# Kernel optimization log

Measured on AMD Instinct MI355X. Metric: run time of the kernel, lower is better.

## Reference

```python
"""Hybrid conditioned decoder trunk: 4 interleaved layers (FoX forgetting attention / chunked causal gMLP),
each followed by a causal depthwise-conv gated FFN; adaLN conditioning on every sub-layer; final RMSNorm.

Inputs:  x (BATCH, SEQ, D_MODEL) float32, c (BATCH, D_MODEL) float32, plus parameters.
Output:  (BATCH, SEQ, D_MODEL)
"""
import jax, jax.numpy as jnp
from jax import lax

D_MODEL = 2048
BATCH = 8
SEQ = 4096
DEPTH = 4

N_MIXERS = 2
N_A = (DEPTH + 1) // 2
N_B = DEPTH // 2
HEAD_DIM = 128
N_HEADS = D_MODEL // HEAD_DIM
Q_BLOCK = 128
CHUNK = 128
D_GM = D_MODEL
GM_GROUP = 128
N_GM_GROUPS = D_GM // GM_GROUP
D_FF = 5504
CONV_W = 3
EPS = 1e-6


def rms_norm(x, g):
    xf = x.astype(jnp.float32)
    y = xf * lax.rsqrt(jnp.mean(xf * xf, axis=-1, keepdims=True) + EPS)
    return (y * g.astype(jnp.float32)).astype(x.dtype)


def modulate(h, shift, scale):
    return h * (1 + scale[:, None, :]) + shift[:, None, :]


def fox_attention(h, w_in, b_f, w_o):
    """Forgetting attention: softmax(q k^T / sqrt(d) + F_t - F_s) v, F = cumsum(log sigmoid(forget logits))."""
    B, S, D = h.shape
    proj = h @ w_in
    q = proj[..., :D].reshape(B, S, N_HEADS, HEAD_DIM).transpose(0, 2, 1, 3)
    k = proj[..., D:2 * D].reshape(B, S, N_HEADS, HEAD_DIM).transpose(0, 2, 1, 3)
    v = proj[..., 2 * D:3 * D].reshape(B, S, N_HEADS, HEAD_DIM).transpose(0, 2, 1, 3)
    f_logit = (proj[..., 3 * D:] + b_f).astype(jnp.float32)
    log_f = jax.nn.log_sigmoid(f_logit)
    F = jnp.cumsum(log_f, axis=1).transpose(0, 2, 1)
    scale = HEAD_DIM ** -0.5
    outs = []
    for i in range(S // Q_BLOCK):
        lo, hi = i * Q_BLOCK, (i + 1) * Q_BLOCK
        qb = q[:, :, lo:hi]
        kb = k[:, :, :hi]
        vb = v[:, :, :hi]
        s = jnp.einsum('bhqd,bhkd->bhqk', qb, kb).astype(jnp.float32) * scale
        s = s + F[:, :, lo:hi, None] - F[:, :, None, :hi]
        q_pos = lo + jnp.arange(Q_BLOCK)
        k_pos = jnp.arange(hi)
        mask = k_pos[None, :] <= q_pos[:, None]
        s = jnp.where(mask, s, -jnp.inf)
        p = jax.nn.softmax(s, axis=-1).astype(v.dtype)
        outs.append(jnp.einsum('bhqk,bhkd->bhqd', p, vb))
    o = jnp.concatenate(outs, axis=2)
    o = o.transpose(0, 2, 1, 3).reshape(B, S, D)
    return o @ w_o


def chunked_gmlp(h, w_in, v_g, w_s, b_s, w_o):
    """gMLP spatial gating within 128-position chunks: u * (W_s v + b), W_s causal lower-triangular per group."""
    B, S, _ = h.shape
    z = jax.nn.gelu(h @ w_in)
    u, v = z[..., :D_GM], z[..., D_GM:]
    v = rms_norm(v, v_g)
    vc = v.reshape(B, S // CHUNK, CHUNK, N_GM_GROUPS, GM_GROUP)
    causal = jnp.tril(jnp.ones((CHUNK, CHUNK), dtype=w_s.dtype))
    w = w_s * causal[None]
    sv = jnp.einsum('gts,bnsgd->bntgd', w, vc)
    sv = sv + b_s.T[None, None, :, :, None]
    gated = u * sv.reshape(B, S, D_GM)
    return gated @ w_o


def conv_ffn(h, w_in, conv_w, conv_b, w_out):
    """Gated MLP with causal depthwise conv (width 3) between up-projection and activation."""
    a = h @ w_in
    S = a.shape[1]
    ap = jnp.pad(a, ((0, 0), (CONV_W - 1, 0), (0, 0)))
    a = (conv_w[0] * ap[:, 0:S] + conv_w[1] * ap[:, 1:S + 1]
         + conv_w[2] * ap[:, 2:S + 2] + conv_b)
    gate, up = a[..., :D_FF], a[..., D_FF:]
    return (jax.nn.silu(gate) * up) @ w_out


def setup_inputs(seed: int = 0) -> dict:
    key = jax.random.key(seed)
    ks = jax.random.split(key, 24)
    f32 = jnp.float32
    nrm = lambda k, shape, s: jax.random.normal(k, shape, f32) * s
    D = D_MODEL
    return {
        "x": nrm(ks[0], (BATCH, SEQ, D), 1.0),
        "c": nrm(ks[1], (BATCH, D), 1.0),
        "mod_w": nrm(ks[2], (DEPTH, D, 6 * D), 0.5 * D ** -0.5),
        "mod_b": nrm(ks[3], (DEPTH, 6 * D), 0.02),
        "mix_norm_g": 1.0 + nrm(ks[4], (DEPTH, D), 0.02),
        "ffn_norm_g": 1.0 + nrm(ks[5], (DEPTH, D), 0.02),
        "attn_w_in": nrm(ks[6], (N_A, D, 3 * D + N_HEADS), D ** -0.5),
        "attn_b_f": jax.random.uniform(ks[7], (N_A, N_HEADS), f32, 1.0, 6.0),
        "attn_w_o": nrm(ks[8], (N_A, D, D), D ** -0.5),
        "gm_w_in": nrm(ks[9], (N_B, D, 2 * D_GM), D ** -0.5),
        "gm_v_g": 1.0 + nrm(ks[10], (N_B, D_GM), 0.02),
        "gm_w_s": nrm(ks[11], (N_B, N_GM_GROUPS, CHUNK, CHUNK), CHUNK ** -0.5),
        "gm_b_s": 1.0 + nrm(ks[12], (N_B, N_GM_GROUPS, CHUNK), 0.1),
        "gm_w_o": nrm(ks[13], (N_B, D_GM, D), D_GM ** -0.5),
        "ffn_w_in": nrm(ks[14], (DEPTH, D, 2 * D_FF), D ** -0.5),
        "ffn_conv_w": nrm(ks[15], (DEPTH, CONV_W, 2 * D_FF), CONV_W ** -0.5),
        "ffn_conv_b": nrm(ks[16], (DEPTH, 2 * D_FF), 0.02),
        "ffn_w_out": nrm(ks[17], (DEPTH, D_FF, D), D_FF ** -0.5),
        "final_g": 1.0 + nrm(ks[18], (D,), 0.02),
    }


def reference(x, c, mod_w, mod_b, mix_norm_g, ffn_norm_g, attn_w_in, attn_b_f, attn_w_o,
              gm_w_in, gm_v_g, gm_w_s, gm_b_s, gm_w_o, ffn_w_in, ffn_conv_w, ffn_conv_b,
              ffn_w_out, final_g):
    c_act = jax.nn.silu(c)
    for i in range(DEPTH):
        mod = c_act @ mod_w[i] + mod_b[i]
        sh1, sc1, g1, sh2, sc2, g2 = jnp.split(mod, 6, axis=-1)
        h = modulate(rms_norm(x, mix_norm_g[i]), sh1, sc1)
        j = i // N_MIXERS
        if i % N_MIXERS == 0:
            y = fox_attention(h, attn_w_in[j], attn_b_f[j], attn_w_o[j])
        else:
            y = chunked_gmlp(h, gm_w_in[j], gm_v_g[j], gm_w_s[j], gm_b_s[j], gm_w_o[j])
        x = x + g1[:, None, :] * y
        h = modulate(rms_norm(x, ffn_norm_g[i]), sh2, sc2)
        x = x + g2[:, None, :] * conv_ffn(h, ffn_w_in[i], ffn_conv_w[i], ffn_conv_b[i], ffn_w_out[i])
    return rms_norm(x, final_g)
```

## Files before the change

### kernel.hip

```cpp
#include <hip/hip_runtime.h>
#include <hip/hip_bf16.h>
#include <cstdio>
#include <cstdint>
__device__ __forceinline__ int ltid() { int t = (int)threadIdx.x; asm volatile("" : "+v"(t)); return t; }
namespace pg8 {
#define PG8_LAS __attribute__((address_space(3)))
typedef unsigned short bf16_t;
typedef short bf16x8 __attribute__((ext_vector_type(8)));
typedef float f32x4 __attribute__((ext_vector_type(4)));
typedef unsigned u32x4 __attribute__((ext_vector_type(4)));
constexpr int BM = 256, BK = 64, HALF = 128, HTB = HALF * BK * 2  , STAGE_BYTES = 8 * HTB, NXCD = 8, WGM = 8;

__host__ __device__ __forceinline__ int lds_byte(int r, int c) { const int st = (r >> 4) * 2 + (c >> 5), rr = r & 15, cc = c & 31, ob = rr * 64 + cc * 2; return st * 1024 + (ob ^ (((ob >> 9) & 1) << 5)); }
__host__ __device__ __forceinline__ void stage_rc(int b, int& R, int& C) { const int st = b / 1024, sb = b % 1024, swz = sb ^ (((sb >> 9) & 1) << 5); R = (st >> 1) * 16 + swz / 64; C = (st & 1) * 32 + (swz % 64) / 2; }
__host__ __device__ __forceinline__ int perm32(int rho) { const int n = rho >> 4, i = rho & 15; return 8 * (i >> 2) + 4 * n + (i & 3); }

struct Unit { int pm, pn; };
struct Gemm { const bf16_t* A; const bf16_t* Bt; int M, N, K; };

struct StaticOrder {
    int nM, nN, nwg, G, c;
    __host__ __device__ void init(int M, int N, int G_, int c_) { nM = M / BM; nN = N / BM; nwg = nM * nN; G = G_; c = c_; }
    __host__ __device__ bool next(int i, Unit& u) const {
        const long L = (long)i * G + c; if (L >= nwg) return false;
// ... 46 lines not shown
        const int tok0 = u.pm * BM, b = tok0 >> 12, s0 = (tok0 & 4095) + wr * 64 + fr;
        const int colt = u.pn * BM, t = colt >> 11, hd0 = (colt & 2047) >> 7;
        bf16_t* base = QKV + (size_t)t * tstride; const float sc = t == 0 ? qscale : 1.0f;
#pragma unroll
        for (int bj = 0; bj < 2; ++bj) { bf16_t* hb = base + ((size_t)(b * 16 + hd0 + bj) * 4096 + s0) * 128 + wc * 32 + 8 * fq;
#pragma unroll
            for (int ai = 0; ai < 2; ++ai)
#pragma unroll
                for (int m = 0; m < 4; ++m) { const f32x4 v0 = acc[ai][bj][m][0] * sc, v1 = acc[ai][bj][m][1] * sc;
                    u32x4 w; w.x = cvt_pk_bf16(v0[0], v0[1]); w.y = cvt_pk_bf16(v0[2], v0[3]); w.z = cvt_pk_bf16(v1[0], v1[1]); w.w = cvt_pk_bf16(v1[2], v1[3]);
                    *(u32x4*)(hb + (size_t)(ai * HALF + m * 16) * 128) = w; } }
    }
};
struct EpiRes {
    static constexpr bool PERM = false, AFTER_DRAIN = false;
    const float* xin; float* xout; const float* gate; int gpitch;
    __device__ __forceinline__ void operator()(const f32x4 (&acc)[2][2][4][2], const Unit& u, int wr, int wc, int fr, int fq) const {
        const int row0 = u.pm * BM + wr * 64 + fr, col0 = u.pn * BM + wc * 32 + 4 * fq, b = (u.pm * BM) >> 12;
        f32x4 gv[2][2];
#pragma unroll
        for (int bj = 0; bj < 2; ++bj)
#pragma unroll
            for (int n = 0; n < 2; ++n) gv[bj][n] = *(const f32x4*)(gate + (size_t)b * gpitch + col0 + bj * HALF + n * 16);
#pragma unroll
        for (int ai = 0; ai < 2; ++ai)
#pragma unroll
            for (int m = 0; m < 4; ++m) { const size_t off = (size_t)(row0 + ai * HALF + m * 16) * 2048 + col0;
#pragma unroll
                for (int bj = 0; bj < 2; ++bj)
#pragma unroll
                    for (int n = 0; n < 2; ++n) { const f32x4 xo = *(const f32x4*)(xin + off + bj * HALF + n * 16);
                        *(f32x4*)(xout + off + bj * HALF + n * 16) = xo + gv[bj][n] * acc[ai][bj][m][n]; }
                asm volatile("" ::: "memory"); }
    }
};
template <class Epi, class Sched, bool ALIGN_EPI = false, bool SP2 = false>
__device__ __forceinline__ void gemm_phase(PG8_LAS unsigned char* lds, const Gemm g, const Sched& S, const Epi& E) {
    const int tid = ltid(), wid = __builtin_amdgcn_readfirstlane(tid >> 6), lane = tid & 63, wr = wid >> 2, wc = wid & 3, fr = lane & 15, fq = lane >> 4;
    const int K = g.K, nt = K / BK;
    unsigned voffA[2], voffB[2];
#pragma unroll
    for (int i = 0; i < 2; ++i) { int R, C; stage_rc(tid * 16 + i * 8192, R, C); const int Rb = Epi::PERM ? ((R & ~31) + perm32(R & 31)) : R;
        voffA[i] = (unsigned)(R * K + C) * 2u; voffB[i] = (unsigned)(Rb * K + C) * 2u; }
    const size_t kstep = (size_t)(BK * 2);
    const size_t hstep = (size_t)HALF * K * 2;
    const size_t tstep = 2 * hstep;
    const unsigned ldsw = (unsigned)wid * 1024u;
    const int aoff = lds_byte(wr * 64 + fr, fq * 8), boff = lds_byte(wc * 32 + fr, fq * 8);
#define PG8_SA(b, h) (((b) * 2 + (h)) * HTB)
#define PG8_SB(b, h) ((4 + (b) * 2 + (h)) * HTB)
#define PG8_STAGE(bufoff, gbase, voff) do { _Pragma("unroll") for (int _i = 0; _i < 2; ++_i) \
        __builtin_amdgcn_global_load_lds((const unsigned*)((const char*)(gbase) + (voff)[_i]), (PG8_LAS unsigned*)(lds + (bufoff) + ldsw + _i * 8192), 16, 0, 0); } while (0)
#define PG8_LDA(dst, b, h) do { _Pragma("unroll") for (int m = 0; m < 4; ++m) _Pragma("unroll") for (int k = 0; k < 2; ++k) dst[m][k] = *(const PG8_LAS bf16x8*)(lds + PG8_SA(b, h) + aoff + m * 2048 + k * 1024); } while (0)
#define PG8_LDB(dst, b, h) do { _Pragma("unroll") for (int n = 0; n < 2; ++n) _Pragma("unroll") for (int k = 0; k < 2; ++k) dst[n][k] = *(const PG8_LAS bf16x8*)(lds + PG8_SB(b, h) + boff + n * 2048 + k * 1024); } while (0)
#define PG8_MMA(ai, bj, At, Bt) do { __builtin_amdgcn_s_setprio(1); _Pragma("unroll") for (int m = 0; m < 4; ++m) _Pragma("unroll") for (int n = 0; n < 2; ++n) _Pragma("unroll") for (int k = 0; k < 2; ++k) \
        acc[ai][bj][m][n] = __builtin_amdgcn_mfma_f32_16x16x32_bf16(Bt[n][k], At[m][k], acc[ai][bj][m][n], 0, 0, 0); __builtin_amdgcn_s_setprio(0); } while (0)
#define PG8_WAIT_V(n) asm volatile("s_waitcnt vmcnt(" #n ")" ::: "memory")
#define PG8_WAIT_L(n) asm volatile("s_waitcnt lgkmcnt(" #n ")" ::: "memory")
#define PG8_BAR __builtin_amdgcn_s_barrier()
#define PG8_SCHED __builtin_amdgcn_sched_barrier(0)
    Unit cur, nxt; int ui = 0;
    if (!S.next(0, cur)) return;
    f32x4 acc[2][2][4][2];
#pragma unroll
    for (int a = 0; a < 2; ++a)
#pragma unroll
// ... 344 lines not shown
    for (;;) {
        const bool more_pass = pass == 0 && it.qb1 != it.qb0, more_item = L + nwg < NITEMS, last = !more_pass && !more_item;
        SwaItem itn = it; int passn = pass + 1, Ln = L;
        if (!more_pass) { passn = 0; Ln = more_item ? L + nwg : L; itn = swa_decode(Ln); }
        const BlockRef<bf16, bf16> nxt = last ? cur : swa_ref<bf16, bf16>(itn, passn, Q, K, V, O, FB);
        causal_swa_block<bf16, bf16>(cur, nxt, SKV, WINDOW, lds, S);
        if (last) break;
        cur = nxt; it = itn; pass = passn; L = Ln;
    }
}
}
constexpr int DM = 2048, NBATCH = 8, SEQ = 4096, DEPTH = 4, NHEAD = 16, HDIM = 128, DFF = 5504, NFF2 = 2 * DFF, MTOK = NBATCH * SEQ;
constexpr int NQKVF = 3 * DM + NHEAD;
constexpr float EPS = 1e-6f;
constexpr int NWAVES = 8;
#ifndef MK_PER_PHASE
#define MK_PER_PHASE 0
#endif
constexpr size_t MiB = 1u << 20;
constexpr size_t WS_CTL = 0, CTL_ZERO_BYTES = 1 * MiB;
constexpr size_t WS_MOD = 1 * MiB;
constexpr size_t WS_LOGF = 3 * MiB;
constexpr size_t WS_FB = 5 * MiB;
constexpr size_t WS_VRSTD = 7 * MiB;
constexpr size_t WS_WF = 7 * MiB + 512 * 1024;
constexpr size_t WS_WQKV = 8 * MiB;
constexpr size_t WS_WO = 56 * MiB;
constexpr size_t WS_WGI = 72 * MiB;
constexpr size_t WS_WGO = 104 * MiB;
constexpr size_t WS_WF1 = 120 * MiB;
constexpr size_t WS_WF2 = 292 * MiB;
constexpr size_t WS_H = 378 * MiB;
constexpr size_t WS_R = 506 * MiB;
constexpr size_t WS_END = WS_R + 688 * MiB;
constexpr int CW_TMO = 0, CW_BAR = 4096;

constexpr int RING_OFF = 0, RING_BYTES = 131072;
constexpr int LDSCTL_OFF = 143360, MISC_OFF = LDSCTL_OFF + 320;
constexpr int LDS_BYTES = 147456;

#define GAS __attribute__((address_space(1)))
#define LAS __attribute__((address_space(3)))
typedef unsigned short bf16;
typedef unsigned v4u __attribute__((ext_vector_type(4)));
typedef unsigned v2u __attribute__((ext_vector_type(2)));
typedef float f32x4 __attribute__((ext_vector_type(4)));
typedef short bf16x8 __attribute__((ext_vector_type(8)));
typedef GAS unsigned gu32;
#define RLX_AGENT __ATOMIC_RELAXED, __HIP_MEMORY_SCOPE_AGENT
#define LDS_WAIT() asm volatile("s_waitcnt lgkmcnt(0)" ::: "memory")
#define VM_WAIT() asm volatile("s_waitcnt vmcnt(0)" ::: "memory")
__device__ __forceinline__ unsigned f2bf(float f) { unsigned u = __builtin_bit_cast(unsigned, f); return (u + 0x7fffu + ((u >> 16) & 1u)) >> 16; }
__device__ __forceinline__ unsigned pk2(float lo, float hi) { return f2bf(lo) | (f2bf(hi) << 16); }
__device__ __forceinline__ float bf2f(unsigned short b) { return __builtin_bit_cast(float, (unsigned)b << 16); }
__device__ __forceinline__ float bflo(unsigned w) { return __builtin_bit_cast(float, w << 16); }
__device__ __forceinline__ float bfhi(unsigned w) { return __builtin_bit_cast(float, w & 0xffff0000u); }
#define XB_TMO      128
#define XB_XCNT(j)  (256  + 64 * (j))
#define XB_XSUB(j)  (1280 + 64 * (j))
#define XB_XGEN(j)  (2304 + 64 * (j))
#define XB_TOP      3328
#define XB_TOPGEN   3392
#define XCD_BAR_WORDS 3456
#define XB_SPIN_CAP (1u << 18)

__device__ __forceinline__ unsigned xb_ld(unsigned* p)              { return __hip_atomic_load((GAS unsigned*)p, __ATOMIC_RELAXED, __HIP_MEMORY_SCOPE_AGENT); }
__device__ __forceinline__ unsigned xb_add(unsigned* p, unsigned v) { return __hip_atomic_fetch_add((GAS unsigned*)p, v, __ATOMIC_RELAXED, __HIP_MEMORY_SCOPE_AGENT); }
__device__ __forceinline__ unsigned xb_xcc_id() { return (unsigned)__builtin_amdgcn_s_getreg((3 << 11) | 20) & 0xFu; }
#define XB_SPIN(cond, bar) do { unsigned _sp = 0; while (cond) { __builtin_amdgcn_s_sleep(1); \
    if ((++_sp & 255u) == 0u) { if (xb_ld(&(bar)[XB_TMO])) break; if (_sp > XB_SPIN_CAP) { xb_add(&(bar)[XB_TMO], 1u); break; } } } } while (0)
// ... 106 lines not shown
                const f32x4 c0 = cp[0], c1 = cp[1];
                acc[0] += w * c0.x; acc[1] += w * c0.y; acc[2] += w * c0.z; acc[3] += w * c0.w;
                acc[4] += w * c1.x; acc[5] += w * c1.y; acc[6] += w * c1.z; acc[7] += w * c1.w;
            }
#pragma unroll
            for (int b = 0; b < 8; ++b) *(LAS f32x4*)(red + (F.wave * 8 + b) * 256 + F.lane * 4) = acc[b];
            __syncthreads();
            for (int o = F.tid; o < 2048; o += NWAVES * 64) { const int b = o >> 8, col = o & 255; float s = 0.f;
#pragma unroll
                for (int w = 0; w < 8; ++w) s += red[(w * 8 + b) * 256 + col];
                mod[((size_t)i * 8 + b) * 12288 + nbase + col] = s + F.in(IN_MODB)[i * 12288 + nbase + col]; }
            __syncthreads();
        }
    }
    LAS float* scr = (LAS float*)(F.lds + RING_OFF + F.wave * 16384);
    const int gw = F.vcu * NWAVES + F.wave, NGW = F.G * NWAVES;
    constexpr int I_QKV = 32 * 192, I_F = 32, I_O = 32 * 64, I_GI = 32 * 128, I_GO = 32 * 64, I_F1 = 32 * 344, I_F2 = 86 * 64;
    constexpr int NITEMS = 2 * (I_QKV + I_F + I_O + I_GI + I_GO) + 4 * (I_F1 + I_F2);
    bf16* Wqkv = (bf16*)((unsigned char*)F.wsg + WS_WQKV); bf16* Wf = (bf16*)((unsigned char*)F.wsg + WS_WF); bf16* Wo = (bf16*)((unsigned char*)F.wsg + WS_WO); bf16* Wgi = (bf16*)((unsigned char*)F.wsg + WS_WGI);
    bf16* Wgo = (bf16*)((unsigned char*)F.wsg + WS_WGO); bf16* Wf1 = (bf16*)((unsigned char*)F.wsg + WS_WF1); bf16* Wf2 = (bf16*)((unsigned char*)F.wsg + WS_WF2);
    for (int it = gw; it < NITEMS; it += NGW) {
        int r = it;
        if (r < 2 * I_QKV) { const int j = r / I_QKV, q = r % I_QKV, kb = q / 192, nb = q % 192;
            transpose_item(F.in(IN_AWIN) + (size_t)j * DM * NQKVF, NQKVF, DM, Wqkv + (size_t)j * 6144 * DM, 64 * kb, 32 * nb, 32 * nb, 32, scr, F.lane); continue; } r -= 2 * I_QKV;
        if (r < 2 * I_F) { const int j = r / I_F, kb = r % I_F;
            transpose_item(F.in(IN_AWIN) + (size_t)j * DM * NQKVF, NQKVF, DM, Wf + (size_t)j * 16 * DM, 64 * kb, 6144, 0, 16, scr, F.lane); continue; } r -= 2 * I_F;
        if (r < 2 * I_O) { const int j = r / I_O, q = r % I_O, kb = q / 64, nb = q % 64;
            transpose_item(F.in(IN_AWO) + (size_t)j * DM * DM, DM, DM, Wo + (size_t)j * DM * DM, 64 * kb, 32 * nb, 32 * nb, 32, scr, F.lane); continue; } r -= 2 * I_O;
        if (r < 2 * I_GI) { const int j = r / I_GI, q = r % I_GI, kb = q / 128, nb = q % 128;
            transpose_item(F.in(IN_GWIN) + (size_t)j * DM * 4096, 4096, DM, Wgi + (size_t)j * 4096 * DM, 64 * kb, 32 * nb, 32 * nb, 32, scr, F.lane); continue; } r -= 2 * I_GI;
        if (r < 2 * I_GO) { const int j = r / I_GO, q = r % I_GO, kb = q / 64, nb = q % 64;
            transpose_item(F.in(IN_GWO) + (size_t)j * DM * DM, DM, DM, Wgo + (size_t)j * DM * DM, 64 * kb, 32 * nb, 32 * nb, 32, scr, F.lane); continue; } r -= 2 * I_GO;
        if (r < 4 * I_F1) { const int j = r / I_F1, q = r % I_F1, kb = q / 344, nb = q % 344;
            transpose_item(F.in(IN_FWIN) + (size_t)j * DM * NFF2, NFF2, DM, Wf1 + (size_t)j * NFF2 * DM, 64 * kb, 32 * nb, 32 * nb, 32, scr, F.lane); continue; } r -= 4 * I_F1;
        { const int j = r / I_F2, q = r % I_F2, kb = q / 64, nb = q % 64;
            transpose_item(F.in(IN_FWOUT) + (size_t)j * DFF * DM, DM, DFF, Wf2 + (size_t)j * DM * DFF, 64 * kb, 32 * nb, 32 * nb, 32, scr, F.lane); }
    }
}
__device__ __forceinline__ void norm_phase(Frame& F, const float* xin, const float* g, const float* shift, const float* scale, bf16* H) {
    const int gw = F.vcu * NWAVES + F.wave, NGW = F.G * NWAVES;
    for (int rb = gw; rb < MTOK / 16; rb += NGW) {
        const int b = (rb * 16) >> 12;
        f32x4 gs[8], sh[8];
#pragma unroll
        for (int j = 0; j < 8; ++j) { const int c4 = F.lane + 64 * j;
            gs[j] = ((const GAS f32x4*)g)[c4] * (((const GAS f32x4*)(scale + (size_t)b * 12288))[c4] + 1.0f); sh[j] = ((const GAS f32x4*)(shift + (size_t)b * 12288))[c4]; }
        for (int r = 0; r < 16; ++r) { const size_t row = (size_t)rb * 16 + r;
            const GAS f32x4* xr = (const GAS f32x4*)(xin + row * DM) + F.lane;
            f32x4 v[8]; float ss = 0.f;
#pragma unroll
            for (int j = 0; j < 8; ++j) { v[j] = xr[64 * j]; ss += (v[j].x * v[j].x + v[j].y * v[j].y) + (v[j].z * v[j].z + v[j].w * v[j].w); }
            const float rstd = 1.0f / sqrtf(wave_sum(ss) * (1.0f / DM) + EPS);
            GAS v2u* o8 = (GAS v2u*)(H + row * DM) + F.lane;
#pragma unroll
            for (int j = 0; j < 8; ++j) { const f32x4 o = v[j] * rstd * gs[j] + sh[j]; v2u w; w.x = pk2(o.x, o.y); w.y = pk2(o.z, o.w); o8[64 * j] = w; } }
    }
}
__device__ __forceinline__ void normf_phase(Frame& F, float* x, const float* g) {
    const int gw = F.vcu * NWAVES + F.wave, NGW = F.G * NWAVES;
    for (int rb = gw; rb < MTOK / 16; rb += NGW) {
        f32x4 gs[8];
#pragma unroll
        for (int j = 0; j < 8; ++j) gs[j] = ((const GAS f32x4*)g)[F.lane + 64 * j];
        for (int r = 0; r < 16; ++r) { const size_t row = (size_t)rb * 16 + r;
            GAS f32x4* xr = (GAS f32x4*)(x + row * DM) + F.lane;
            f32x4 v[8]; float ss = 0.f;
#pragma unroll
// ... 52 lines not shown
    bf16x8 aw[8]; int gcur = -1;
    for (int item = F.bid; item < (MTOK / 256) * 16; item += F.G) {
        const int g = item & 15, pnl = item >> 4; const size_t row0 = (size_t)pnl * 256;
        if (g != gcur) { gcur = g;
            const float* wr_ = Ws + ((size_t)g * 128 + t0 + r32) * 128 + 8 * hi;
#pragma unroll
            for (int ks = 0; ks < 8; ++ks) { const f32x4 a = *(const GAS f32x4*)(wr_ + 16 * ks), b = *(const GAS f32x4*)(wr_ + 16 * ks + 4); const int s0 = 16 * ks + 8 * hi; int t = t0 + r32; asm volatile("" : "+v"(t));
                v4u w; w.x = pk2(s0 + 0 <= t ? a.x : 0.f, s0 + 1 <= t ? a.y : 0.f); w.y = pk2(s0 + 2 <= t ? a.z : 0.f, s0 + 3 <= t ? a.w : 0.f);
                       w.z = pk2(s0 + 4 <= t ? b.x : 0.f, s0 + 5 <= t ? b.y : 0.f); w.w = pk2(s0 + 6 <= t ? b.z : 0.f, s0 + 7 <= t ? b.w : 0.f);
                aw[ks] = __builtin_bit_cast(bf16x8, w); } }
#pragma unroll 2
        for (int ps = 0; ps < 8; ++ps) { const int idx = ps * (NWAVES * 64) + F.tid, row = idx >> 4, c8 = (idx & 15) * 8, s = row & 127;
            const v4u w = *(const GAS v4u*)(Z + (row0 + row) * 4096 + 2048 + g * 128 + c8); const float rs = VRSTD[row0 + row];
            const f32x4 g0 = *(const GAS f32x4*)(vg + g * 128 + c8), g1 = *(const GAS f32x4*)(vg + g * 128 + c8 + 4);
            v4u o; o.x = pk2(bflo(w.x) * rs * g0.x, bfhi(w.x) * rs * g0.y); o.y = pk2(bflo(w.y) * rs * g0.z, bfhi(w.y) * rs * g0.w);
                   o.z = pk2(bflo(w.z) * rs * g1.x, bfhi(w.z) * rs * g1.y); o.w = pk2(bflo(w.w) * rs * g1.z, bfhi(w.w) * rs * g1.w);
            *(LAS v4u*)(F.lds + RING_OFF + ((row >> 7) * 2 + (s >> 6)) * 16384 + fox::v_st(s & 63, c8)) = o; }
        __syncthreads();
        f32x16 o[4] = {};
        fox::pv_tile<0, false>(o, vb0, aw[0], aw[1], aw[2], aw[3], true);
        if (t0 >= 64) fox::pv_tile<1, false>(o, vb0, aw[4], aw[5], aw[6], aw[7], true);
        { const size_t lrow = row0 + c * 128 + t0 + 4 * hi;
          const bf16* ub = Z + lrow * 4096 + g * 128 + r32; bf16* ob = GT + lrow * DM + g * 128 + r32; const float* bb = bs + g * 128 + t0 + 4 * hi;
#pragma unroll
          for (int r = 0; r < 16; ++r) { const int ro = (r & 3) + 8 * (r >> 2); const bf16* up = ub + (size_t)ro * 4096; bf16* op = ob + (size_t)ro * DM; asm volatile("" : "+v"(up), "+v"(op));
            const float bias = bb[ro];
#pragma unroll
            for (int d0 = 0; d0 < 4; ++d0) { const float u = bf2f(*(const GAS bf16*)(up + d0 * 32)); const float v = u * (o[d0][r] + bias);
                const float vn = __shfl_xor(v, 1);
                if ((r32 & 1) == 0) *(GAS unsigned*)(op + d0 * 32) = pk2(v, vn); } } }
        __syncthreads();
    }
}
__device__ __forceinline__ void conv_phase(Frame& F, const bf16* A, int tok0, int rows, const float* cw, const float* cb, bf16* ACT) {
    const int nitems = (rows / 16) * (DFF / 8);
    for (int item = F.bid * (NWAVES * 64) + F.tid; item < nitems; item += F.G * NWAVES * 64) {
        const int run = item / (DFF / 8), c8 = (item % (DFF / 8)) * 8, r0 = run * 16, t0 = (tok0 + r0) & (SEQ - 1);
        float wg[3][8], wu[3][8], bg[8], bu[8];
#pragma unroll
        for (int j = 0; j < 3; ++j)
#pragma unroll
            for (int e = 0; e < 8; ++e) { wg[j][e] = cw[j * NFF2 + c8 + e]; wu[j][e] = cw[j * NFF2 + DFF + c8 + e]; }
#pragma unroll
        for (int e = 0; e < 8; ++e) { bg[e] = cb[c8 + e]; bu[e] = cb[DFF + c8 + e]; }
        float g2[8], g1[8], u2[8], u1[8];
        if (t0 >= 2) { const v4u a = *(const GAS v4u*)(A + (size_t)(r0 - 2) * NFF2 + c8), bq = *(const GAS v4u*)(A + (size_t)(r0 - 1) * NFF2 + c8);
                       const v4u c = *(const GAS v4u*)(A + (size_t)(r0 - 2) * NFF2 + DFF + c8), d = *(const GAS v4u*)(A + (size_t)(r0 - 1) * NFF2 + DFF + c8);
#pragma unroll
            for (int e = 0; e < 4; ++e) { g2[2 * e] = bflo(a[e]); g2[2 * e + 1] = bfhi(a[e]); g1[2 * e] = bflo(bq[e]); g1[2 * e + 1] = bfhi(bq[e]);
                                          u2[2 * e] = bflo(c[e]); u2[2 * e + 1] = bfhi(c[e]); u1[2 * e] = bflo(d[e]); u1[2 * e + 1] = bfhi(d[e]); } }
        else {
#pragma unroll
            for (int e = 0; e < 8; ++e) { g2[e] = 0.f; g1[e] = 0.f; u2[e] = 0.f; u1[e] = 0.f; } }
        for (int r = 0; r < 16; ++r) {
            const v4u a = *(const GAS v4u*)(A + (size_t)(r0 + r) * NFF2 + c8), c = *(const GAS v4u*)(A + (size_t)(r0 + r) * NFF2 + DFF + c8);
            float g0[8], u0[8], o[8];
#pragma unroll
            for (int e = 0; e < 4; ++e) { g0[2 * e] = bflo(a[e]); g0[2 * e + 1] = bfhi(a[e]); u0[2 * e] = bflo(c[e]); u0[2 * e + 1] = bfhi(c[e]); }
#pragma unroll
            for (int e = 0; e < 8; ++e) { const float cg = wg[0][e] * g2[e] + wg[1][e] * g1[e] + wg[2][e] * g0[e] + bg[e], cu = wu[0][e] * u2[e] + wu[1][e] * u1[e] + wu[2][e] * u0[e] + bu[e];
                o[e] = cg / (1.0f + __expf(-cg)) * cu; g2[e] = g1[e]; g1[e] = g0[e]; u2[e] = u1[e]; u1[e] = u0[e]; }
            v4u w; w.x = pk2(o[0], o[1]); w.y = pk2(o[2], o[3]); w.z = pk2(o[4], o[5]); w.w = pk2(o[6], o[7]);
            *(GAS v4u*)(ACT + (size_t)(tok0 + r0 + r) * DFF + c8) = w; }
    }
}
constexpr int NPHASE = 1 + DEPTH * 11 + 1;
struct Args { const float* in[19]; float* out; unsigned char* ws; int ph_lo, ph_hi; };
static_assert(sizeof(Args) == 19 * 8 + 8 + 8 + 8, "Args has no padding bytes");
#ifndef MK_EN
#define MK_EN 0xffffffffu
#endif
#define EN(k) (((MK_EN) >> (k)) & 1u)
#ifndef MK_REP
#define MK_REP 0u
#endif
#define REPN(k) ((((MK_REP) >> (k)) & 1u) ? 2 : 1)
#define W_MOD   ((float*)((unsigned char*)F.wsg + WS_MOD))
#define W_H     ((bf16*)((unsigned char*)F.wsg + WS_H))
#define W_Q     ((bf16*)((unsigned char*)F.wsg + WS_R))
#define W_K     ((bf16*)((unsigned char*)F.wsg + WS_R + 128 * MiB))
#define W_V     ((bf16*)((unsigned char*)F.wsg + WS_R + 256 * MiB))
#define W_Z     ((bf16*)((unsigned char*)F.wsg + WS_R))
#define W_A     ((bf16*)((unsigned char*)F.wsg + WS_R))
#define W_ACT   ((bf16*)((unsigned char*)F.wsg + WS_R + 344 * MiB))
#define W_LOGF  ((float*)((unsigned char*)F.wsg + WS_LOGF))
#define W_FB    ((float*)((unsigned char*)F.wsg + WS_FB))
#define W_VRSTD ((float*)((unsigned char*)F.wsg + WS_VRSTD))
#define W_MODI  (W_MOD + (size_t)i * 8 * 12288)
#define X_IN    ((i == 0) ? F.in(IN_X) : (const float*)(float*)F.outg)
__global__ void __launch_bounds__(NWAVES * 64, 2) mega_fwd(Args args) {
    extern __shared__ __attribute__((aligned(16))) unsigned char lds[];
    Frame F;
    F.lds = (LAS unsigned char*)lds; F.ldsg = (char*)lds;
    F.MISC = (volatile LAS unsigned*)(F.lds + MISC_OFF);
    for (int u = threadIdx.x; u < (LDS_BYTES - LDSCTL_OFF) / 4; u += NWAVES * 64) ((LAS unsigned*)(F.lds + LDSCTL_OFF))[u] = 0u;
    __syncthreads();
    if (threadIdx.x == 0) {
        const int G = gridDim.x, bx = blockIdx.x; const unsigned long long kp = (unsigned long long)__builtin_amdgcn_kernarg_segment_ptr(), wp = (unsigned long long)args.ws, op = (unsigned long long)args.out;
        F.MISC[MW_BID] = (unsigned)bx; F.MISC[MW_G] = (unsigned)G; F.MISC[MW_VCU] = (unsigned)((G % 8 == 0) ? (bx % 8) * (G / 8) + bx / 8 : bx);
        F.MISC[MW_INP] = (unsigned)kp; F.MISC[MW_INP_HI] = (unsigned)(kp >> 32); F.MISC[MW_WS] = (unsigned)wp; F.MISC[MW_WS_HI] = (unsigned)(wp >> 32); F.MISC[MW_OUT] = (unsigned)op; F.MISC[MW_OUT_HI] = (unsigned)(op >> 32);
    }
    __syncthreads();
    XcdBarrier bar; bar.bar = (unsigned*)(args.ws + WS_CTL) + CW_BAR; bar.x = 0; bar.st = nullptr;
    if (!MK_PER_PHASE) bar = xcd_barrier_post((unsigned*)(args.ws + WS_CTL) + CW_BAR, F.MISC + 8);
    const int lo = args.ph_lo, hi = args.ph_hi;
    int ph = 0;
#define RUN() (lo <= ph && ph < hi && relaunder(F))
#define SEAM() do { if (!MK_PER_PHASE) { if (lo <= ph && ph + 1 < hi) { relaunder(F); bar.bar = (unsigned*)((unsigned char*)F.wsg + WS_CTL) + CW_BAR; asm volatile("" : "+s"(bar.x)); xcd_barrier(bar); } } ++ph; } while (0)

    if (EN(0) && RUN()) for (int rep_ = 0; rep_ < REPN(0); ++rep_) pro_phase(F);
    SEAM();
    for (int i = 0; i < DEPTH; ++i) {
        const int j = i >> 1;
        if (EN(1) && RUN()) for (int rep_ = 0; rep_ < REPN(1); ++rep_) norm_phase(F, X_IN, F.in(IN_MIXG) + i * DM, W_MODI, W_MODI + DM, W_H);
        SEAM();
        if ((i & 1) == 0) {
            if (EN(2) && RUN()) for (int rep_ = 0; rep_ < REPN(2); ++rep_) {
// ... 3 lines not shown
                pg8::gemm_phase<pg8::EpiQKV, pg8::StaticOrder, true, true>(F.lds + RING_OFF, g, S, E);
            }
            SEAM();
            if (EN(3) && RUN()) for (int rep_ = 0; rep_ < REPN(3); ++rep_) cum_phase(F, W_LOGF, W_FB);
            SEAM();
            if (EN(4) && RUN()) for (int rep_ = 0; rep_ < REPN(4); ++rep_) fox::att_phase(F.ldsg + RING_OFF, (const fox::bf16*)W_Q, (const fox::bf16*)W_K, (const fox::bf16*)W_V, (fox::bf16*)W_H, W_FB, F.bid, F.G);
            SEAM();
            if (EN(5) && RUN()) for (int rep_ = 0; rep_ < REPN(5); ++rep_) {
                pg8::Gemm g{W_H, (const bf16*)((unsigned char*)F.wsg + WS_WO) + (size_t)j * DM * DM, MTOK, DM, DM}; pg8::StaticOrder S; S.init(MTOK, DM, F.G, F.bid);
                pg8::EpiRes E{X_IN, (float*)F.outg, W_MODI + 2 * DM, 12288};
                pg8::gemm_phase<pg8::EpiRes, pg8::StaticOrder, true, true>(F.lds + RING_OFF, g, S, E);
            }
            SEAM();
        } else {
            if (EN(6) && RUN()) for (int rep_ = 0; rep_ < REPN(6); ++rep_) {
                pg8::Gemm g{W_H, (const bf16*)((unsigned char*)F.wsg + WS_WGI) + (size_t)j * 4096 * DM, MTOK, 4096, DM}; pg8::StaticOrder S; S.init(MTOK, 4096, F.G, F.bid);
                pg8::EpiStore<1> E{W_Z, 4096};
                pg8::gemm_phase<pg8::EpiStore<1>, pg8::StaticOrder, true, true>(F.lds + RING_OFF, g, S, E);
            }
            SEAM();
            if (EN(7) && RUN()) for (int rep_ = 0; rep_ < REPN(7); ++rep_) vstat_phase(F, W_Z, W_VRSTD);
            SEAM();
            if (EN(8) && RUN()) for (int rep_ = 0; rep_ < REPN(8); ++rep_) gate_phase(F, W_Z, W_VRSTD, F.in(IN_GVG) + j * DM, F.in(IN_GWS) + (size_t)j * 16 * 128 * 128, F.in(IN_GBS) + j * 16 * 128, W_H);
            SEAM();
            if (EN(9) && RUN()) for (int rep_ = 0; rep_ < REPN(9); ++rep_) {
                pg8::Gemm g{W_H, (const bf16*)((unsigned char*)F.wsg + WS_WGO) + (size_t)j * DM * DM, MTOK, DM, DM}; pg8::StaticOrder S; S.init(MTOK, DM, F.G, F.bid);
                pg8::EpiRes E{X_IN, (float*)F.outg, W_MODI + 2 * DM, 12288};
                pg8::gemm_phase<pg8::EpiRes, pg8::StaticOrder, true, true>(F.lds + RING_OFF, g, S, E);
            }
            SEAM();
        }
        if (EN(10) && RUN()) for (int rep_ = 0; rep_ < REPN(10); ++rep_) norm_phase(F, (float*)F.outg, F.in(IN_FFNG) + i * DM, W_MODI + 3 * DM, W_MODI + 4 * DM, W_H);
        SEAM();
        for (int half = 0; half < 2; ++half) {
            if (EN(11) && RUN()) for (int rep_ = 0; rep_ < REPN(11); ++rep_) {
                pg8::Gemm g{W_H + (size_t)half * (MTOK / 2) * DM, (const bf16*)((unsigned char*)F.wsg + WS_WF1) + (size_t)i * NFF2 * DM, MTOK / 2, NFF2, DM}; pg8::StaticOrder S; S.init(MTOK / 2, NFF2, F.G, F.bid);
                pg8::EpiStore<0> E{W_A, NFF2};
                pg8::gemm_phase<pg8::EpiStore<0>, pg8::StaticOrder, true, true>(F.lds + RING_OFF, g, S, E);
            }
            SEAM();
            if (EN(12) && RUN()) for (int rep_ = 0; rep_ < REPN(12); ++rep_) conv_phase(F, W_A, half * (MTOK / 2), MTOK / 2, F.in(IN_FCW) + (size_t)i * 3 * NFF2, F.in(IN_FCB) + (size_t)i * NFF2, W_ACT);
            SEAM();
        }
        if (EN(13) && RUN()) for (int rep_ = 0; rep_ < REPN(13); ++rep_) {
            pg8::Gemm g{W_ACT, (const bf16*)((unsigned char*)F.wsg + WS_WF2) + (size_t)i * DM * DFF, MTOK, DM, DFF}; pg8::StaticOrder S; S.init(MTOK, DM, F.G, F.bid);
            pg8::EpiRes E{(float*)F.outg, (float*)F.outg, W_MODI + 5 * DM, 12288};
            pg8::gemm_phase<pg8::EpiRes, pg8::StaticOrder, true, true>(F.lds + RING_OFF, g, S, E);
        }
        SEAM();
    }
    if (EN(14) && RUN()) for (int rep_ = 0; rep_ < REPN(14); ++rep_) normf_phase(F, (float*)F.outg, F.in(IN_FING));
#undef RUN
#undef SEAM
}

extern "C" void kernel_launch(void* const* d_in, const int* in_sizes, int n_in, void* d_out, int out_size, void* d_ws, size_t ws_size, hipStream_t stream) {
    static int grid = 0;
    if (grid == 0) {
        if (n_in != 19 || out_size != MTOK * DM || ws_size < WS_END) { fprintf(stderr, "kernel_launch: unexpected shapes (n_in %d, out %d, ws %zu < %zu)\n", n_in, out_size, ws_size, (size_t)WS_END); grid = -1; return; }
        int dev = 0, cus = 0, per_cu = 0;
        if (hipGetDevice(&dev) != hipSuccess || hipDeviceGetAttribute(&cus, hipDeviceAttributeMultiprocessorCount, dev) != hipSuccess) { grid = -1; return; }
        if (hipFuncSetAttribute((const void*)mega_fwd, hipFuncAttributeMaxDynamicSharedMemorySize, LDS_BYTES) != hipSuccess) { fprintf(stderr, "kernel_launch: hipFuncSetAttribute failed\n"); grid = -1; return; }
        if (hipOccupancyMaxActiveBlocksPerMultiprocessor(&per_cu, (const void*)mega_fwd, NWAVES * 64, LDS_BYTES) != hipSuccess || per_cu < 1) { fprintf(stderr, "kernel_launch: occupancy query says %d\n", per_cu); }
        (void)hipGetLastError();
        grid = cus;
    }
    if (grid < 0) return;
    if (hipMemsetAsync((char*)d_ws + WS_CTL, 0, CTL_ZERO_BYTES, stream) != hipSuccess) return;
    Args a{};
    for (int i = 0; i < 19; ++i) a.in[i] = (const float*)d_in[i];
    a.out = (float*)d_out; a.ws = (unsigned char*)d_ws;
#if MK_PER_PHASE
    for (int p = 0; p < NPHASE; ++p) { a.ph_lo = p; a.ph_hi = p + 1; hipLaunchKernelGGL(mega_fwd, dim3(grid), dim3(NWAVES * 64), LDS_BYTES, stream, a); }
#else
    a.ph_lo = 0; a.ph_hi = NPHASE; hipLaunchKernelGGL(mega_fwd, dim3(grid), dim3(NWAVES * 64), LDS_BYTES, stream, a);
#endif
// ... 2 lines not shown
```

Measured before the change: 15.02 ms.

## Fuse causal depthwise conv and SwiGLU gating into FFN input GEMM epilogue

The FFN-in GEMM weights are permuted so each output tile holds matching gate and up channels. The epilogue then applies the 3-tap causal conv in registers, using DPP lane shifts and an LDS exchange between row groups, and writes the gated bf16 activation directly. Tile-boundary rows are handled by a small fix-up phase that reads fp32 halo rows saved to workspace. This removes the bf16 round trip of the 2*D_FF intermediate, the separate conv pass, and the two-half split with its extra barriers. The cost is a heavier epilogue, a more intricate halo scheme, and one extra small phase.

```diff
diff --git a/kernel.hip b/kernel.hip
--- a/kernel.hip
+++ b/kernel.hip
@@ -102,6 +102,70 @@
                     for (int n = 0; n < 2; ++n) { const f32x4 xo = *(const f32x4*)(xin + off + bj * HALF + n * 16);
                         *(f32x4*)(xout + off + bj * HALF + n * 16) = xo + gv[bj][n] * acc[ai][bj][m][n]; }
                 asm volatile("" ::: "memory"); }
+    }
+};
+__device__ __forceinline__ int f2i(float v) { return __builtin_bit_cast(int, v); }
+__device__ __forceinline__ float i2f(int v) { return __builtin_bit_cast(float, v); }
+template <int SH> __device__ __forceinline__ float dpp_ror(float v) { return i2f(__builtin_amdgcn_update_dpp(0, f2i(v), 0x120 + SH, 0xf, 0xf, true)); }
+template <int SH> __device__ __forceinline__ float dpp_shr_fill(float fill, float cur) { return i2f(__builtin_amdgcn_update_dpp(f2i(fill), f2i(cur), 0x110 + SH, 0xf, 0xf, false)); }
+struct EpiConv {
+    static constexpr bool PERM = true, AFTER_DRAIN = false;
+    bf16_t* ACT; const float* cw; const float* cb; float* HALO; PG8_LAS float* X;
+    __device__ __forceinline__ void operator()(f32x4 (&acc)[2][2][4][2], const Unit& u, int wr, int wc, int fr, int fq) const {
+        const int tcol = wc * 32 + 8 * fq, ch0 = u.pn * 128 + tcol;
+        if (fr >= 14) {
+#pragma unroll
+            for (int ai = 0; ai < 2; ++ai)
+#pragma unroll
+                for (int bj = 0; bj < 2; ++bj)
+#pragma unroll
+                    for (int n = 0; n < 2; ++n) *(PG8_LAS f32x4*)(X + (((ai * 2 + wr) * 2 + (fr - 14)) * 256) + bj * 128 + tcol + 4 * n) = acc[ai][bj][3][n];
+            if (wr == 1) {
+#pragma unroll
+                for (int bj = 0; bj < 2; ++bj)
+#pragma unroll
+                    for (int n = 0; n < 2; ++n) *(f32x4*)(HALO + ((size_t)u.pm * 4 + 2 + (fr - 14)) * 11008 + bj * 5504 + ch0 + 4 * n) = acc[1][bj][3][n]; }
+        }
+        if (fr < 2 && wr == 0) {
+#pragma unroll
+            for (int bj = 0; bj < 2; ++bj)
+#pragma unroll
+                for (int n = 0; n < 2; ++n) *(f32x4*)(HALO + ((size_t)u.pm * 4 + fr) * 11008 + bj * 5504 + ch0 + 4 * n) = acc[0][bj][0][n]; }
+        asm volatile("s_waitcnt lgkmcnt(0)" ::: "memory"); __builtin_amdgcn_s_barrier(); asm volatile("" ::: "memory");
+#pragma unroll
+        for (int bj = 0; bj < 2; ++bj) {
+            f32x4 w0[2], w1[2], w2[2], bb[2];
+#pragma unroll
+            for (int n = 0; n < 2; ++n) { const float* p = cw + bj * 5504 + ch0 + 4 * n; w0[n] = *(const f32x4*)p; w1[n] = *(const f32x4*)(p + 11008); w2[n] = *(const f32x4*)(p + 2 * 11008); bb[n] = *(const f32x4*)(cb + bj * 5504 + ch0 + 4 * n); }
+            __builtin_amdgcn_sched_barrier(0);
+#pragma unroll
+            for (int ai = 0; ai < 2; ++ai) { const int g = ai * 2 + wr;
+#pragma unroll
+                for (int n = 0; n < 2; ++n) {
+                    f32x4 h1 = (f32x4){0.f, 0.f, 0.f, 0.f}, h2 = h1;
+                    if (g > 0) { h1 = *(const PG8_LAS f32x4*)(X + (((g - 1) * 2 + 1) * 256) + bj * 128 + tcol + 4 * n); h2 = *(const PG8_LAS f32x4*)(X + (((g - 1) * 2 + (fr & 1)) * 256) + bj * 128 + tcol + 4 * n); }
+#pragma unroll
+                    for (int m = 3; m >= 0; --m) { const f32x4 x = acc[ai][bj][m][n]; f32x4 r;
+#pragma unroll
+                        for (int e = 0; e < 4; ++e) { float f1, f2;
+                            if (m > 0) { const float xp = acc[ai][bj][m - 1][n][e]; f1 = dpp_ror<1>(xp); f2 = dpp_ror<2>(xp); } else { f1 = h1[e]; f2 = h2[e]; }
+                            const float p1 = dpp_shr_fill<1>(f1, x[e]), p2 = dpp_shr_fill<2>(f2, x[e]);
+                            r[e] = bb[n][e] + w2[n][e] * x[e] + w1[n][e] * p1 + w0[n][e] * p2; }
+                        asm volatile("" : "+v"(r));
+                        acc[ai][bj][m][n] = r; }
+                    __builtin_amdgcn_sched_barrier(0); } }
+        }
+        const int row0 = u.pm * BM + wr * 64 + fr;
+#pragma unroll
+        for (int ai = 0; ai < 2; ++ai)
+#pragma unroll
+            for (int m = 0; m < 4; ++m) { f32x4 o[2];
+#pragma unroll
+                for (int n = 0; n < 2; ++n)
+#pragma unroll
+                    for (int e = 0; e < 4; ++e) { const float gt = acc[ai][0][m][n][e]; o[n][e] = gt * __builtin_amdgcn_rcpf(1.0f + __builtin_amdgcn_exp2f(gt * -1.4426950408889634f)) * acc[ai][1][m][n][e]; }
+                u32x4 w; w.x = cvt_pk_bf16(o[0][0], o[0][1]); w.y = cvt_pk_bf16(o[0][2], o[0][3]); w.z = cvt_pk_bf16(o[1][0], o[1][1]); w.w = cvt_pk_bf16(o[1][2], o[1][3]);
+                *(u32x4*)(ACT + (size_t)(row0 + ai * HALF + m * 16) * 5504 + ch0) = w; }
     }
 };
 template <class Epi, class Sched, bool ALIGN_EPI = false, bool SP2 = false>
@@ -512,10 +576,10 @@
 constexpr size_t WS_WF2 = 292 * MiB;
 constexpr size_t WS_H = 378 * MiB;
 constexpr size_t WS_R = 506 * MiB;
-constexpr size_t WS_END = WS_R + 688 * MiB;
+constexpr size_t WS_END = WS_R + 384 * MiB;
 constexpr int CW_TMO = 0, CW_BAR = 4096;
 
-constexpr int RING_OFF = 0, RING_BYTES = 131072;
+constexpr int RING_OFF = 0, RING_BYTES = 131072, XCH_OFF = 131072;
 constexpr int LDSCTL_OFF = 143360, MISC_OFF = LDSCTL_OFF + 320;
 constexpr int LDS_BYTES = 147456;
 
@@ -688,7 +752,8 @@
         if (r < 2 * I_GO) { const int j = r / I_GO, q = r % I_GO, kb = q / 64, nb = q % 64;
             transpose_item(F.in(IN_GWO) + (size_t)j * DM * DM, DM, DM, Wgo + (size_t)j * DM * DM, 64 * kb, 32 * nb, 32 * nb, 32, scr, F.lane); continue; } r -= 2 * I_GO;
         if (r < 4 * I_F1) { const int j = r / I_F1, q = r % I_F1, kb = q / 344, nb = q % 344;
-            transpose_item(F.in(IN_FWIN) + (size_t)j * DM * NFF2, NFF2, DM, Wf1 + (size_t)j * NFF2 * DM, 64 * kb, 32 * nb, 32 * nb, 32, scr, F.lane); continue; } r -= 4 * I_F1;
+            const int n0 = 32 * nb, isup = n0 >= DFF, cch = n0 - isup * DFF;
+            transpose_item(F.in(IN_FWIN) + (size_t)j * DM * NFF2, NFF2, DM, Wf1 + (size_t)j * NFF2 * DM, 64 * kb, n0, 256 * (cch >> 7) + 128 * isup + (cch & 127), 32, scr, F.lane); continue; } r -= 4 * I_F1;
         { const int j = r / I_F2, q = r % I_F2, kb = q / 64, nb = q % 64;
             transpose_item(F.in(IN_FWOUT) + (size_t)j * DFF * DM, DM, DFF, Wf2 + (size_t)j * DM * DFF, 64 * kb, 32 * nb, 32 * nb, 32, scr, F.lane); }
     }
@@ -807,39 +872,25 @@
         __syncthreads();
     }
 }
-__device__ __forceinline__ void conv_phase(Frame& F, const bf16* A, int tok0, int rows, const float* cw, const float* cb, bf16* ACT) {
-    const int nitems = (rows / 16) * (DFF / 8);
-    for (int item = F.bid * (NWAVES * 64) + F.tid; item < nitems; item += F.G * NWAVES * 64) {
-        const int run = item / (DFF / 8), c8 = (item % (DFF / 8)) * 8, r0 = run * 16, t0 = (tok0 + r0) & (SEQ - 1);
-        float wg[3][8], wu[3][8], bg[8], bu[8];
-#pragma unroll
-        for (int j = 0; j < 3; ++j)
-#pragma unroll
-            for (int e = 0; e < 8; ++e) { wg[j][e] = cw[j * NFF2 + c8 + e]; wu[j][e] = cw[j * NFF2 + DFF + c8 + e]; }
-#pragma unroll
-        for (int e = 0; e < 8; ++e) { bg[e] = cb[c8 + e]; bu[e] = cb[DFF + c8 + e]; }
-        float g2[8], g1[8], u2[8], u1[8];
-        if (t0 >= 2) { const v4u a = *(const GAS v4u*)(A + (size_t)(r0 - 2) * NFF2 + c8), bq = *(const GAS v4u*)(A + (size_t)(r0 - 1) * NFF2 + c8);
-                       const v4u c = *(const GAS v4u*)(A + (size_t)(r0 - 2) * NFF2 + DFF + c8), d = *(const GAS v4u*)(A + (size_t)(r0 - 1) * NFF2 + DFF + c8);
-#pragma unroll
-            for (int e = 0; e < 4; ++e) { g2[2 * e] = bflo(a[e]); g2[2 * e + 1] = bfhi(a[e]); g1[2 * e] = bflo(bq[e]); g1[2 * e + 1] = bfhi(bq[e]);
-                                          u2[2 * e] = bflo(c[e]); u2[2 * e + 1] = bfhi(c[e]); u1[2 * e] = bflo(d[e]); u1[2 * e + 1] = bfhi(d[e]); } }
-        else {
-#pragma unroll
-            for (int e = 0; e < 8; ++e) { g2[e] = 0.f; g1[e] = 0.f; u2[e] = 0.f; u1[e] = 0.f; } }
-        for (int r = 0; r < 16; ++r) {
-            const v4u a = *(const GAS v4u*)(A + (size_t)(r0 + r) * NFF2 + c8), c = *(const GAS v4u*)(A + (size_t)(r0 + r) * NFF2 + DFF + c8);
-            float g0[8], u0[8], o[8];
-#pragma unroll
-            for (int e = 0; e < 4; ++e) { g0[2 * e] = bflo(a[e]); g0[2 * e + 1] = bfhi(a[e]); u0[2 * e] = bflo(c[e]); u0[2 * e + 1] = bfhi(c[e]); }
-#pragma unroll
-            for (int e = 0; e < 8; ++e) { const float cg = wg[0][e] * g2[e] + wg[1][e] * g1[e] + wg[2][e] * g0[e] + bg[e], cu = wu[0][e] * u2[e] + wu[1][e] * u1[e] + wu[2][e] * u0[e] + bu[e];
-                o[e] = cg / (1.0f + __expf(-cg)) * cu; g2[e] = g1[e]; g1[e] = g0[e]; u2[e] = u1[e]; u1[e] = u0[e]; }
-            v4u w; w.x = pk2(o[0], o[1]); w.y = pk2(o[2], o[3]); w.z = pk2(o[4], o[5]); w.w = pk2(o[6], o[7]);
-            *(GAS v4u*)(ACT + (size_t)(tok0 + r0 + r) * DFF + c8) = w; }
-    }
-}
-constexpr int NPHASE = 1 + DEPTH * 11 + 1;
+__device__ __forceinline__ float silu1(float v) { return v * __builtin_amdgcn_rcpf(1.0f + __builtin_amdgcn_exp2f(v * -1.4426950408889634f)); }
+__device__ __forceinline__ void fix_phase(Frame& F, const float* HALO, const float* cw, const float* cb, bf16* ACT) {
+    constexpr int C4 = DFF / 4;
+    for (int item = F.bid * (NWAVES * 64) + F.tid; item < (MTOK / 256) * C4; item += F.G * NWAVES * 64) {
+        const int pm = item / C4, c4 = (item % C4) * 4; if ((pm & 15) == 0) continue;
+        f32x4 r0[2], r1[2];
+#pragma unroll
+        for (int part = 0; part < 2; ++part) { const int col = part * DFF + c4;
+            const f32x4 am2 = *(const GAS f32x4*)(HALO + ((size_t)(pm - 1) * 4 + 2) * NFF2 + col), am1 = *(const GAS f32x4*)(HALO + ((size_t)(pm - 1) * 4 + 3) * NFF2 + col);
+            const f32x4 a0 = *(const GAS f32x4*)(HALO + ((size_t)pm * 4 + 0) * NFF2 + col), a1 = *(const GAS f32x4*)(HALO + ((size_t)pm * 4 + 1) * NFF2 + col);
+            const f32x4 w0 = *(const GAS f32x4*)(cw + col), w1 = *(const GAS f32x4*)(cw + NFF2 + col), w2 = *(const GAS f32x4*)(cw + 2 * NFF2 + col), b = *(const GAS f32x4*)(cb + col);
+            r0[part] = b + w0 * am2 + w1 * am1 + w2 * a0; r1[part] = b + w0 * am1 + w1 * a0 + w2 * a1; }
+        v2u o0, o1;
+        o0.x = pk2(silu1(r0[0].x) * r0[1].x, silu1(r0[0].y) * r0[1].y); o0.y = pk2(silu1(r0[0].z) * r0[1].z, silu1(r0[0].w) * r0[1].w);
+        o1.x = pk2(silu1(r1[0].x) * r1[1].x, silu1(r1[0].y) * r1[1].y); o1.y = pk2(silu1(r1[0].z) * r1[1].z, silu1(r1[0].w) * r1[1].w);
+        *(GAS v2u*)(ACT + ((size_t)pm * 256) * DFF + c4) = o0; *(GAS v2u*)(ACT + ((size_t)pm * 256 + 1) * DFF + c4) = o1;
+    }
+}
+constexpr int NPHASE = 1 + DEPTH * 9 + 1;
 struct Args { const float* in[19]; float* out; unsigned char* ws; int ph_lo, ph_hi; };
 static_assert(sizeof(Args) == 19 * 8 + 8 + 8 + 8, "Args has no padding bytes");
 #ifndef MK_EN
@@ -856,8 +907,8 @@
 #define W_K     ((bf16*)((unsigned char*)F.wsg + WS_R + 128 * MiB))
 #define W_V     ((bf16*)((unsigned char*)F.wsg + WS_R + 256 * MiB))
 #define W_Z     ((bf16*)((unsigned char*)F.wsg + WS_R))
-#define W_A     ((bf16*)((unsigned char*)F.wsg + WS_R))
-#define W_ACT   ((bf16*)((unsigned char*)F.wsg + WS_R + 344 * MiB))
+#define W_ACT   ((bf16*)((unsigned char*)F.wsg + WS_R))
+#define W_HALO  ((float*)((unsigned char*)F.wsg + WS_R + 344 * MiB))
 #define W_LOGF  ((float*)((unsigned char*)F.wsg + WS_LOGF))
 #define W_FB    ((float*)((unsigned char*)F.wsg + WS_FB))
 #define W_VRSTD ((float*)((unsigned char*)F.wsg + WS_VRSTD))
@@ -927,16 +978,14 @@
         }
         if (EN(10) && RUN()) for (int rep_ = 0; rep_ < REPN(10); ++rep_) norm_phase(F, (float*)F.outg, F.in(IN_FFNG) + i * DM, W_MODI + 3 * DM, W_MODI + 4 * DM, W_H);
         SEAM();
-        for (int half = 0; half < 2; ++half) {
-            if (EN(11) && RUN()) for (int rep_ = 0; rep_ < REPN(11); ++rep_) {
-                pg8::Gemm g{W_H + (size_t)half * (MTOK / 2) * DM, (const bf16*)((unsigned char*)F.wsg + WS_WF1) + (size_t)i * NFF2 * DM, MTOK / 2, NFF2, DM}; pg8::StaticOrder S; S.init(MTOK / 2, NFF2, F.G, F.bid);
-                pg8::EpiStore<0> E{W_A, NFF2};
-                pg8::gemm_phase<pg8::EpiStore<0>, pg8::StaticOrder, true, true>(F.lds + RING_OFF, g, S, E);
-            }
-            SEAM();
-            if (EN(12) && RUN()) for (int rep_ = 0; rep_ < REPN(12); ++rep_) conv_phase(F, W_A, half * (MTOK / 2), MTOK / 2, F.in(IN_FCW) + (size_t)i * 3 * NFF2, F.in(IN_FCB) + (size_t)i * NFF2, W_ACT);
-            SEAM();
+        if (EN(11) && RUN()) for (int rep_ = 0; rep_ < REPN(11); ++rep_) {
+            pg8::Gemm g{W_H, (const bf16*)((unsigned char*)F.wsg + WS_WF1) + (size_t)i * NFF2 * DM, MTOK, NFF2, DM}; pg8::StaticOrder S; S.init(MTOK, NFF2, F.G, F.bid);
+            pg8::EpiConv E{W_ACT, F.in(IN_FCW) + (size_t)i * 3 * NFF2, F.in(IN_FCB) + (size_t)i * NFF2, W_HALO, (LAS float*)(F.lds + XCH_OFF)};
+            pg8::gemm_phase<pg8::EpiConv, pg8::StaticOrder, true, true>(F.lds + RING_OFF, g, S, E);
         }
+        SEAM();
+        if (EN(12) && RUN()) for (int rep_ = 0; rep_ < REPN(12); ++rep_) fix_phase(F, W_HALO, F.in(IN_FCW) + (size_t)i * 3 * NFF2, F.in(IN_FCB) + (size_t)i * NFF2, W_ACT);
+        SEAM();
         if (EN(13) && RUN()) for (int rep_ = 0; rep_ < REPN(13); ++rep_) {
             pg8::Gemm g{W_ACT, (const bf16*)((unsigned char*)F.wsg + WS_WF2) + (size_t)i * DM * DFF, MTOK, DM, DFF}; pg8::StaticOrder S; S.init(MTOK, DM, F.G, F.bid);
             pg8::EpiRes E{(float*)F.outg, (float*)F.outg, W_MODI + 5 * DM, 12288};
```

Measured after the change: 14.00 ms. 1.07x faster.
